# Performance work log

Measured on AMD Instinct MI355X. Metric: run time of the kernel, lower is better.

## Reference

```python
"""One layer of a hybrid autoregressive decoder trunk with parallel head groups (Hymba-style).

Input  x: (BATCH, SEQ, D_MODEL) float32.  Output: (BATCH, SEQ, D_MODEL).
Layer:  h = RMSNorm(x); ONE combined input projection whose columns are split between
  mixer A: gated DeltaNet (causal short conv on q/k/v, L2-normed q/k, per-head decay and beta,
           chunked delta rule, gated per-head RMSNorm output)
  mixer B: LongNet-style dilated sliding-window attention, (window, dilation) in
           (128,1),(512,4),(2048,16); keys gathered by stride, branch outputs merged with
           weights given by their softmax denominators; NoPE.
  concat(A, B) -> ONE output projection -> residual add;
  RMSNorm -> gated MLP with causal depthwise conv (width 3) between up-projection and SiLU gate
  -> residual add.  Final RMSNorm.
"""
import math
import jax, jax.numpy as jnp
from jax import lax

D_MODEL = 1024
BATCH = 8
SEQ = 2048
DEPTH = 1

GDN_HEADS = 4
GDN_HEAD_DIM = 128
GDN_WIDTH = GDN_HEADS * GDN_HEAD_DIM
GDN_CONV = 4
GDN_CHUNK = 64
DIL_HEADS = 8
DIL_HEAD_DIM = 64
DIL_WIDTH = DIL_HEADS * DIL_HEAD_DIM
DIL_PATTERNS = ((128, 1), (512, 4), (2048, 16))
BAND_BLOCK = 128
MIX_WIDTH = GDN_WIDTH + DIL_WIDTH
IN_COLS = 3 * GDN_WIDTH + GDN_WIDTH + 2 * GDN_HEADS + 3 * DIL_WIDTH
D_FF = 2816
FFN_CONV = 3
EPS = 1e-6


def rmsnorm(x, w):
    xf = x.astype(jnp.float32)
    y = xf * lax.rsqrt(jnp.mean(xf * xf, axis=-1, keepdims=True) + EPS)
    return (y * w.astype(jnp.float32)).astype(x.dtype)


def l2norm(x):
    return x * lax.rsqrt(jnp.sum(x * x, axis=-1, keepdims=True) + EPS)


def causal_dwconv(x, w):
    K = w.shape[0]
    S = x.shape[1]
    xp = jnp.pad(x, ((0, 0), (K - 1, 0), (0, 0)))
    out = xp[:, 0:S, :] * w[0]
    for i in range(1, K):
        out = out + xp[:, i:i + S, :] * w[i]
    return out


def gated_delta_rule(q, k, v, g, beta):
    """Chunked gated delta rule.  q,k: (B,S,H,Dk), v: (B,S,H,Dv), g (log decay), beta: (B,S,H).
    S_t = a_t (I - b_t k_t k_t^T) S_{t-1} + b_t k_t v_t^T ; o_t = S_t^T q_t  (S: Dk x Dv)."""
    B, S, H, Dk = q.shape
    Dv = v.shape[-1]
    C = GDN_CHUNK
    nc = S // C

    def chunk_vec(t):
        return t.reshape(B, nc, C, H, t.shape[-1]).transpose(1, 0, 3, 2, 4)

    def chunk_sc(t):
        return t.reshape(B, nc, C, H).transpose(1, 0, 3, 2)

    qc, kc, vc = chunk_vec(q), chunk_vec(k), chunk_vec(v)
    bc = chunk_sc(beta)
    gc = jnp.cumsum(chunk_sc(g), axis=-1)
    idx = jnp.arange(C)
    incl = idx[:, None] >= idx[None, :]
    strict = idx[:, None] > idx[None, :]
    diff = gc[..., :, None] - gc[..., None, :]
    dec_incl = jnp.where(incl, jnp.exp(jnp.where(incl, diff, 0.0)), 0.0)
    dec_strict = jnp.where(strict, dec_incl, 0.0)
    kk = jnp.einsum('nbhtd,nbhjd->nbhtj', kc, kc)
    lmat = dec_strict * kk * bc[..., None, :]
    gam = jnp.exp(gc)[..., None]
    rhs = jnp.concatenate([vc, gam * kc], axis=-1)
    sol = lax.linalg.triangular_solve(lmat, rhs, left_side=True, lower=True, unit_diagonal=True)
    u_v, w_k = sol[..., :Dv], sol[..., Dv:]
    attn = dec_incl * jnp.einsum('nbhtd,nbhjd->nbhtj', qc, kc) * bc[..., None, :]
    q_dec = gam * qc
    k_end = kc * (jnp.exp(gc[..., -1:] - gc) * bc)[..., None]
    g_end = jnp.exp(gc[..., -1])

    def step(state, xs):
        uv, wk, qd, at, ke, ge = xs
        u = uv - jnp.einsum('bhck,bhkv->bhcv', wk, state)
        o = jnp.einsum('bhck,bhkv->bhcv', qd, state) + jnp.einsum('bhcj,bhjv->bhcv', at, u)
        state = ge[..., None, None] * state + jnp.einsum('bhck,bhcv->bhkv', ke, u)
        return state, o

    s0 = jnp.zeros((B, H, Dk, Dv), jnp.float32)
    _, o = lax.scan(step, s0, (u_v, w_k, q_dec, attn, k_end, g_end))
    return o.transpose(1, 0, 3, 2, 4).reshape(B, S, H, Dv)


def band_attention(q, k, v, n_back):
    """Causal banded attention over a (strided) subsequence: query l sees keys l-n_back..l.
    q,k,v: (..., L, Dh) float32 (q pre-scaled).  Returns unnormalised num, denominator, max."""
    L, Dh = q.shape[-2], q.shape[-1]
    nb = -(-L // BAND_BLOCK)
    pad = nb * BAND_BLOCK - L
    padcfg = [(0, 0)] * (q.ndim - 2) + [(0, pad), (0, 0)]
    lead = q.shape[:-2]

    def blocks(t):
        return jnp.pad(t, padcfg).reshape(*lead, nb, BAND_BLOCK, Dh)

    qb, kb, vb = blocks(q), blocks(k), blocks(v)

    def with_prev(t):
        prev = jnp.concatenate([jnp.zeros_like(t[..., :1, :, :]), t[..., :-1, :, :]], axis=-3)
        return jnp.concatenate([prev, t], axis=-2)

    kk, vv = with_prev(kb), with_prev(vb)
    s = jnp.einsum('...nqd,...nkd->...nqk', qb, kk)
    blk = jnp.arange(nb)[:, None, None] * BAND_BLOCK
    qpos = blk + jnp.arange(BAND_BLOCK)[None, :, None]
    kpos = blk - BAND_BLOCK + jnp.arange(2 * BAND_BLOCK)[None, None, :]
    dist = qpos - kpos
    valid = (dist >= 0) & (dist <= n_back) & (kpos >= 0)
    s = jnp.where(valid, s, -jnp.inf)
    m = jnp.max(s, axis=-1)
    p = jnp.exp(s - m[..., None])
    den = jnp.sum(p, axis=-1)
    num = jnp.einsum('...nqk,...nkd->...nqd', p, vv)
    num = num.reshape(*lead, nb * BAND_BLOCK, Dh)[..., :L, :]
    den = den.reshape(*lead, nb * BAND_BLOCK)[..., :L]
    m = m.reshape(*lead, nb * BAND_BLOCK)[..., :L]
    return num, den, m


def dilated_attention(q, k, v):
    """q,k,v: (B,S,H,Dh).  Each (window, dilation) branch attends to t, t-d, ..., t-window;
    branches merged by their softmax denominators.  Returns (B,S,H*Dh) float32."""
    B, S, H, Dh = q.shape
    qf = q.astype(jnp.float32).transpose(0, 2, 1, 3) * (Dh ** -0.5)
    kf = k.astype(jnp.float32).transpose(0, 2, 1, 3)
    vf = v.astype(jnp.float32).transpose(0, 2, 1, 3)
    nums, dens, ms = [], [], []
    for window, dil in DIL_PATTERNS:
        L = S // dil

        def stride(t):
            return t.reshape(B, H, L, dil, Dh).transpose(0, 1, 3, 2, 4)

        num, den, m = band_attention(stride(qf), stride(kf), stride(vf), window // dil)
        nums.append(num.transpose(0, 1, 3, 2, 4).reshape(B, H, S, Dh))
        dens.append(den.transpose(0, 1, 3, 2).reshape(B, H, S))
        ms.append(m.transpose(0, 1, 3, 2).reshape(B, H, S))
    m_all = jnp.maximum(jnp.maximum(ms[0], ms[1]), ms[2])
    wts = [jnp.exp(mi - m_all) for mi in ms]
    num_tot = wts[0][..., None] * nums[0] + wts[1][..., None] * nums[1] + wts[2][..., None] * nums[2]
    den_tot = wts[0] * dens[0] + wts[1] * dens[1] + wts[2] * dens[2]
    out = num_tot / den_tot[..., None]
    return out.transpose(0, 2, 1, 3).reshape(B, S, H * Dh)


def hybrid_layer(x, norm1_w, w_in, conv_qkv_w, a_log, dt_bias, gdn_norm_w, w_out,
                 norm2_w, w_up, ffn_conv_w, w_down):
    B, S, _ = x.shape
    h = rmsnorm(x, norm1_w)
    proj = h @ w_in
    o1 = 3 * GDN_WIDTH
    o2 = o1 + GDN_WIDTH
    o3 = o2 + GDN_HEADS
    o4 = o3 + GDN_HEADS
    qkv_a, z_a, b_a, a_a, qkv_b = (proj[..., :o1], proj[..., o1:o2], proj[..., o2:o3],
                                   proj[..., o3:o4], proj[..., o4:])
    qkv_a = jax.nn.silu(causal_dwconv(qkv_a, conv_qkv_w)).astype(jnp.float32)
    qa = qkv_a[..., :GDN_WIDTH].reshape(B, S, GDN_HEADS, GDN_HEAD_DIM)
    ka = qkv_a[..., GDN_WIDTH:2 * GDN_WIDTH].reshape(B, S, GDN_HEADS, GDN_HEAD_DIM)
    va = qkv_a[..., 2 * GDN_WIDTH:].reshape(B, S, GDN_HEADS, GDN_HEAD_DIM)
    qa = l2norm(qa) * (GDN_HEAD_DIM ** -0.5)
    ka = l2norm(ka)
    beta = jax.nn.sigmoid(b_a.astype(jnp.float32))
    g = -jnp.exp(a_log.astype(jnp.float32)) * jax.nn.softplus(
        a_a.astype(jnp.float32) + dt_bias.astype(jnp.float32))
    o_a = gated_delta_rule(qa, ka, va, g, beta)
    z = z_a.astype(jnp.float32).reshape(B, S, GDN_HEADS, GDN_HEAD_DIM)
    o_a = (rmsnorm(o_a, gdn_norm_w) * jax.nn.silu(z)).reshape(B, S, GDN_WIDTH).astype(x.dtype)
    qb = qkv_b[..., :DIL_WIDTH].reshape(B, S, DIL_HEADS, DIL_HEAD_DIM)
    kb = qkv_b[..., DIL_WIDTH:2 * DIL_WIDTH].reshape(B, S, DIL_HEADS, DIL_HEAD_DIM)
    vb = qkv_b[..., 2 * DIL_WIDTH:].reshape(B, S, DIL_HEADS, DIL_HEAD_DIM)
    o_b = dilated_attention(qb, kb, vb).astype(x.dtype)
    x = x + jnp.concatenate([o_a, o_b], axis=-1) @ w_out
    h = rmsnorm(x, norm2_w)
    u = causal_dwconv(h @ w_up, ffn_conv_w)
    gate, up = u[..., :D_FF], u[..., D_FF:]
    x = x + (jax.nn.silu(gate) * up) @ w_down
    return x


def setup_inputs(seed: int = 0) -> dict:
    key = jax.random.key(seed)
    ks = jax.random.split(key, 14)
    f32 = jnp.float32
    x = jax.random.normal(ks[0], (BATCH, SEQ, D_MODEL), f32)
    norm1_w = 1.0 + 0.02 * jax.random.normal(ks[1], (DEPTH, D_MODEL), f32)
    w_in = jax.random.normal(ks[2], (DEPTH, D_MODEL, IN_COLS), f32) * D_MODEL ** -0.5
    conv_qkv_w = jax.random.normal(ks[3], (DEPTH, GDN_CONV, 3 * GDN_WIDTH), f32) * GDN_CONV ** -0.5
    a_log = jnp.log(jax.random.uniform(ks[4], (DEPTH, GDN_HEADS), f32, 1.0, 16.0))
    dt = jnp.exp(jax.random.uniform(ks[5], (DEPTH, GDN_HEADS), f32, math.log(1e-3), math.log(1e-1)))
    dt_bias = dt + jnp.log(-jnp.expm1(-dt))
    gdn_norm_w = 1.0 + 0.02 * jax.random.normal(ks[6], (DEPTH, GDN_HEAD_DIM), f32)
    w_out = jax.random.normal(ks[7], (DEPTH, MIX_WIDTH, D_MODEL), f32) * MIX_WIDTH ** -0.5
    norm2_w = 1.0 + 0.02 * jax.random.normal(ks[8], (DEPTH, D_MODEL), f32)
    w_up = jax.random.normal(ks[9], (DEPTH, D_MODEL, 2 * D_FF), f32) * D_MODEL ** -0.5
    ffn_conv_w = jax.random.normal(ks[10], (DEPTH, FFN_CONV, 2 * D_FF), f32) * FFN_CONV ** -0.5
    w_down = jax.random.normal(ks[11], (DEPTH, D_FF, D_MODEL), f32) * D_FF ** -0.5
    final_norm_w = 1.0 + 0.02 * jax.random.normal(ks[12], (D_MODEL,), f32)
    return {"x": x, "norm1_w": norm1_w, "w_in": w_in, "conv_qkv_w": conv_qkv_w,
            "a_log": a_log, "dt_bias": dt_bias, "gdn_norm_w": gdn_norm_w, "w_out": w_out,
            "norm2_w": norm2_w, "w_up": w_up, "ffn_conv_w": ffn_conv_w, "w_down": w_down,
            "final_norm_w": final_norm_w}


def reference(x, norm1_w, w_in, conv_qkv_w, a_log, dt_bias, gdn_norm_w, w_out,
              norm2_w, w_up, ffn_conv_w, w_down, final_norm_w):
    for l in range(DEPTH):
        x = hybrid_layer(x, norm1_w[l], w_in[l], conv_qkv_w[l], a_log[l], dt_bias[l],
                         gdn_norm_w[l], w_out[l], norm2_w[l], w_up[l], ffn_conv_w[l], w_down[l])
    return rmsnorm(x, final_norm_w)
```

## Files before the change

kernel.hip:

```cpp
#include <hip/hip_runtime.h>
#include <hip/hip_cooperative_groups.h>
#include <cstdio>
#include <cstdint>
namespace cg = cooperative_groups;
namespace pg8 {
#define PG8_LAS __attribute__((address_space(3)))
typedef unsigned short bf16_t;
typedef short bf16x8 __attribute__((ext_vector_type(8)));
typedef float f32x4 __attribute__((ext_vector_type(4)));
typedef unsigned u32x4 __attribute__((ext_vector_type(4)));
constexpr int BM = 256, BK = 64, HALF = 128, HTB = HALF * BK * 2  , STAGE_BYTES = 8 * HTB, NXCD = 8, WGM = 8;

__host__ __device__ __forceinline__ int lds_byte(int r, int c) { const int st = (r >> 4) * 2 + (c >> 5), rr = r & 15, cc = c & 31, ob = rr * 64 + cc * 2; return st * 1024 + (ob ^ (((ob >> 9) & 1) << 5)); }
__host__ __device__ __forceinline__ void stage_rc(int b, int& R, int& C) { const int st = b / 1024, sb = b % 1024, swz = sb ^ (((sb >> 9) & 1) << 5); R = (st >> 1) * 16 + swz / 64; C = (st & 1) * 32 + (swz % 64) / 2; }
__host__ __device__ __forceinline__ int perm32(int rho) { const int n = rho >> 4, i = rho & 15; return 8 * (i >> 2) + 4 * n + (i & 3); }

struct Unit { int pm, pn; };
struct Gemm { const bf16_t* A; const bf16_t* Bt; int M, N, K; };

struct StaticOrder {
    int nM, nN, nwg, G, c;
    __host__ __device__ void init(int M, int N, int G_, int c_) { nM = M / BM; nN = N / BM; nwg = nM * nN; G = G_; c = c_; }
    __host__ __device__ bool next(int i, Unit& u) const {
        const long L = (long)i * G + c; if (L >= nwg) return false;
// ... 68 lines not shown
#pragma unroll
            for (int ai = 0; ai < 2; ++ai) { const float sc = rsqrtf(ssq[u.pm * BM + ai * HALF + wr * 64 + 48 + fr] * (1.0f / 1024.0f) + RMS_EPS);
#pragma unroll
                for (int bj = 0; bj < 2; ++bj)
#pragma unroll
                    for (int n = 0; n < 2; ++n) { const f32x4 v = acc[ai][bj][3][n] * sc; *(PG8_LAS f32x4*)(halo + (((wr * 2 + ai) * 2 + (fr - 14)) * 256 + bj * 128 + cl + 4 * n)) = v;
                        if (ai == 1 && wr == 1) *(f32x4*)(YH + ((size_t)(u.pm * 22 + u.pn) * 2 + (fr - 14)) * 256 + bj * 128 + cl + 4 * n) = v; } }
        }
        asm volatile("s_waitcnt lgkmcnt(0)" ::: "memory"); __builtin_amdgcn_s_barrier(); asm volatile("" ::: "memory");
        typedef unsigned u32x2v __attribute__((ext_vector_type(2)));
#pragma unroll 1
        for (int n = 0; n < 2; ++n) {
            asm volatile("" : "+v"(fr), "+v"(fq));
            cl = wc * 32 + 8 * fq; ch = u.pn * 128 + cl;
            f32x4 w[3][2];
#pragma unroll
            for (int i = 0; i < 3; ++i)
#pragma unroll
                for (int bj = 0; bj < 2; ++bj) w[i][bj] = *(const f32x4*)(fw + (size_t)i * 5632 + bj * 2816 + ch + 4 * n);
#pragma unroll
            for (int ai = 0; ai < 2; ++ai) {
                const bool top = (ai == 0 && wr == 0);
                const int pblk = (ai == 0) ? 0 : (wr == 0 ? 2 : 1);
                f32x4 q1[2], q2[2];
#pragma unroll
                for (int bj = 0; bj < 2; ++bj) { const f32x4 pv = top ? (f32x4){0.f, 0.f, 0.f, 0.f} : *(const PG8_LAS f32x4*)(halo + ((pblk * 2 + (fr & 1)) * 256 + bj * 128 + cl + 4 * n));
#pragma unroll
                    for (int k = 0; k < 4; ++k) { q1[bj][k] = dpp_ror1(pv[k]); q2[bj][k] = dpp_ror2(pv[k]); } }
#pragma unroll
                for (int m = 0; m < 4; ++m) {
                    const int row = u.pm * BM + ai * HALF + wr * 64 + m * 16 + fr; const float sc = rsqrtf(ssq[row] * (1.0f / 1024.0f) + RMS_EPS);
                    f32x4 cu[2];
#pragma unroll
                    for (int bj = 0; bj < 2; ++bj) { const f32x4 ya = (n == 0) ? acc[ai][bj][m][0] : acc[ai][bj][m][1];
#pragma unroll
                        for (int k = 0; k < 4; ++k) { const float y = ya[k] * sc;
                            const float a1 = dpp_ror1(y), a2 = dpp_ror2(y);
                            const float p1 = (fr == 0) ? q1[bj][k] : a1, p2 = (fr < 2) ? q2[bj][k] : a2;
                            cu[bj][k] = w[2][bj][k] * y + w[1][bj][k] * p1 + w[0][bj][k] * p2; q1[bj][k] = a1; q2[bj][k] = a2; } }
                    if (top && m == 0 && fr < 2 && (u.pm & 7) != 0) {
#pragma unroll
                        for (int bj = 0; bj < 2; ++bj) *(f32x4*)(UPART + ((size_t)(u.pm * 22 + u.pn) * 2 + fr) * 256 + bj * 128 + cl + 4 * n) = cu[bj];
                    }
                    u32x2v o;
#define PG8_SG(k_) (cu[0][k_] * __builtin_amdgcn_rcpf(1.0f + __expf(-cu[0][k_])) * cu[1][k_])
                    o.x = cvt_pk_bf16(PG8_SG(0), PG8_SG(1)); o.y = cvt_pk_bf16(PG8_SG(2), PG8_SG(3));
#undef PG8_SG
                    *(u32x2v*)(ACT + (size_t)row * 2816 + ch + 4 * n) = o;
                    asm volatile("" ::: "memory");
                }
            }
        }
        asm volatile("s_waitcnt lgkmcnt(0)" ::: "memory"); __builtin_amdgcn_s_barrier(); asm volatile("" ::: "memory");
    }
};
template <class Epi, class Sched, bool ALIGN_EPI = false, bool SP2 = false>
__device__ __forceinline__ void gemm_phase(PG8_LAS unsigned char* lds, const Gemm g, const Sched& S, const Epi& E) {
    const int tid = threadIdx.x, wid = __builtin_amdgcn_readfirstlane(tid >> 6), lane = tid & 63, wr = wid >> 2, wc = wid & 3, fr = lane & 15, fq = lane >> 4;
    const int K = g.K, nt = K / BK;
    unsigned voffA[2], voffB[2];
#pragma unroll
    for (int i = 0; i < 2; ++i) { int R, C; stage_rc(tid * 16 + i * 8192, R, C); const int Rb = Epi::PERM ? ((R & ~31) + perm32(R & 31)) : R;
        voffA[i] = (unsigned)(R * K + C) * 2u; voffB[i] = (unsigned)(Rb * K + C) * 2u; }
    const size_t kstep = (size_t)(BK * 2);
    const size_t hstep = (size_t)HALF * K * 2;
    const size_t tstep = 2 * hstep;
    const unsigned ldsw = (unsigned)wid * 1024u;
    const int aoff = lds_byte(wr * 64 + fr, fq * 8), boff = lds_byte(wc * 32 + fr, fq * 8);
#define PG8_SA(b, h) (((b) * 2 + (h)) * HTB)
#define PG8_SB(b, h) ((4 + (b) * 2 + (h)) * HTB)
#define PG8_STAGE(bufoff, gbase, voff) do { _Pragma("unroll") for (int _i = 0; _i < 2; ++_i) \
        __builtin_amdgcn_global_load_lds((const unsigned*)((const char*)(gbase) + (voff)[_i]), (PG8_LAS unsigned*)(lds + (bufoff) + ldsw + _i * 8192), 16, 0, 0); } while (0)
#define PG8_LDA(dst, b, h) do { _Pragma("unroll") for (int m = 0; m < 4; ++m) _Pragma("unroll") for (int k = 0; k < 2; ++k) dst[m][k] = *(const PG8_LAS bf16x8*)(lds + PG8_SA(b, h) + aoff + m * 2048 + k * 1024); } while (0)
#define PG8_LDB(dst, b, h) do { _Pragma("unroll") for (int n = 0; n < 2; ++n) _Pragma("unroll") for (int k = 0; k < 2; ++k) dst[n][k] = *(const PG8_LAS bf16x8*)(lds + PG8_SB(b, h) + boff + n * 2048 + k * 1024); } while (0)
#define PG8_MMA(ai, bj, At, Bt) do { __builtin_amdgcn_s_setprio(1); _Pragma("unroll") for (int m = 0; m < 4; ++m) _Pragma("unroll") for (int n = 0; n < 2; ++n) _Pragma("unroll") for (int k = 0; k < 2; ++k) \
        acc[ai][bj][m][n] = __builtin_amdgcn_mfma_f32_16x16x32_bf16(Bt[n][k], At[m][k], acc[ai][bj][m][n], 0, 0, 0); __builtin_amdgcn_s_setprio(0); } while (0)
#define PG8_WAIT_V(n) asm volatile("s_waitcnt vmcnt(" #n ")" ::: "memory")
#define PG8_WAIT_L(n) asm volatile("s_waitcnt lgkmcnt(" #n ")" ::: "memory")
#define PG8_BAR __builtin_amdgcn_s_barrier()
#define PG8_SCHED __builtin_amdgcn_sched_barrier(0)
    Unit cur, nxt; int ui = 0;
    if (!S.next(0, cur)) return;
    f32x4 acc[2][2][4][2];
#pragma unroll
    for (int a = 0; a < 2; ++a)
#pragma unroll
        for (int b = 0; b < 2; ++b)
#pragma unroll
            for (int m = 0; m < 4; ++m)
#pragma unroll
                for (int n = 0; n < 2; ++n) acc[a][b][m][n] = (f32x4){0.f, 0.f, 0.f, 0.f};
    bf16x8 At[4][2], B0[2][2], B1[2][2];
    const char* cA = (const char*)g.A + (size_t)cur.pm * tstep; const char* cB = (const char*)g.Bt + (size_t)cur.pn * tstep;
    S.a_ready(cur);
    if constexpr (SP2) {
        PG8_STAGE(PG8_SB(0, 0), cB, voffB); PG8_STAGE(PG8_SB(0, 1), cB + hstep, voffB); PG8_STAGE(PG8_SA(0, 0), cA, voffA); PG8_STAGE(PG8_SA(0, 1), cA + hstep, voffA);
        if (wr == 1) PG8_BAR;
        PG8_WAIT_V(2); PG8_BAR;
        PG8_STAGE(PG8_SB(1, 0), cB + kstep, voffB); PG8_STAGE(PG8_SA(1, 0), cA + kstep, voffA); PG8_STAGE(PG8_SB(1, 1), cB + hstep + kstep, voffB);
        PG8_WAIT_V(6); PG8_BAR;
    } else {
        PG8_STAGE(PG8_SB(0, 0), cB, voffB); PG8_STAGE(PG8_SA(0, 0), cA, voffA); PG8_STAGE(PG8_SB(0, 1), cB + hstep, voffB); PG8_STAGE(PG8_SA(0, 1), cA + hstep, voffA);
        if (wr == 1) PG8_BAR;
        PG8_WAIT_V(4); PG8_BAR;
        PG8_STAGE(PG8_SB(1, 0), cB + kstep, voffB); PG8_STAGE(PG8_SA(1, 0), cA + kstep, voffA); PG8_STAGE(PG8_SB(1, 1), cB + hstep + kstep, voffB);
        PG8_WAIT_V(6); PG8_BAR;
// ... 31 lines not shown
            PG8_BAR; PG8_WAIT_L(0); PG8_MMA(0, 1, At, B1); PG8_BAR;
            PG8_LDA(At, 1, 1); PG8_STAGE(PG8_SA(1, 0), a3, voffA);
            PG8_BAR; PG8_WAIT_L(0); PG8_MMA(1, 0, At, B0); PG8_BAR; PG8_SCHED;
            PG8_STAGE(PG8_SB(1, 1), b3 + hstep, voffB);
            PG8_WAIT_V(6); PG8_BAR; PG8_MMA(1, 1, At, B1); PG8_BAR;
            }
        }
        if constexpr (ALIGN_EPI) { if (wr == 0) PG8_BAR; }
        if constexpr (!Epi::AFTER_DRAIN) { E(acc, cur, wr, wc, fr, fq); S.done(cur); }
        if (!has_next) break;
#pragma unroll
        for (int a = 0; a < 2; ++a)
#pragma unroll
            for (int b = 0; b < 2; ++b)
#pragma unroll
                for (int m = 0; m < 4; ++m)
#pragma unroll
                    for (int n = 0; n < 2; ++n) acc[a][b][m][n] = (f32x4){0.f, 0.f, 0.f, 0.f};
        cur = nxt; cA = nA; cB = nB; ++ui;
        if constexpr (ALIGN_EPI) { if (wr == 1) PG8_BAR; }
    }
    PG8_WAIT_V(0);
    if constexpr (!ALIGN_EPI) { if (wr == 0) PG8_BAR; }
    PG8_BAR;
    if constexpr (Epi::AFTER_DRAIN) { E.fused(acc, cur, wr, wc, fr, fq, lds, wid, lane); S.done(cur); }
#undef PG8_SA
#undef PG8_SB
#undef PG8_STAGE
#undef PG8_LDA
#undef PG8_LDB
#undef PG8_MMA
#undef PG8_WAIT_V
#undef PG8_WAIT_L
#undef PG8_BAR
#undef PG8_SCHED
}
}
#ifndef PG8_SP2
#define PG8_SP2 true
#endif
#ifndef PG8_ALIGN
#define PG8_ALIGN true
#endif
constexpr int NB = 8, SEQ = 2048, DM = 1024, M = NB * SEQ;
constexpr int GH = 4, GD = 128, GW = 512, AH = 8, AD = 64;
constexpr int INC = 3592, NP = 3584;
constexpr int DFF = 2816, NUP = 2 * DFF;
constexpr int PC_QA = 0, PC_KA = 512, PC_VA = 1024, PC_Z = 1536, PC_QB = 2048, PC_KB = 2560, PC_VB = 3072;
constexpr size_t MiB = 1u << 20;
constexpr size_t WS_CTL = 0, WS_AB = 1 * MiB, WS_SSQ = 1 * MiB + 768 * 1024, WS_WIN = 2 * MiB, WS_WOUT = 9 * MiB, WS_WUP = 11 * MiB, WS_WDN = 22 * MiB;
constexpr size_t WS_XN = 28 * MiB, WS_PROJ = 60 * MiB, WS_CAT = 172 * MiB, WS_OA = 204 * MiB, WS_Y = 60 * MiB, WS_ACT = 148 * MiB, WS_END = 256 * MiB;
using pg8::RMS_EPS;
constexpr size_t WS_YH = 236 * MiB, WS_UPART = 240 * MiB;
constexpr size_t WS_GE = WS_SSQ + 65536;
constexpr int GOPS_CHUNK = 57344;
constexpr int SCAN_BUF = GOPS_CHUNK + 16384;
constexpr int NWAVES = 8, NTHR = 512;
constexpr int LDS_BYTES = 155648;
#define LAS __attribute__((address_space(3)))
typedef unsigned short bf16;
typedef unsigned v4u __attribute__((ext_vector_type(4)));
typedef unsigned v2u __attribute__((ext_vector_type(2)));
typedef float f32x4 __attribute__((ext_vector_type(4)));
__device__ __forceinline__ float bf2f(unsigned b) { return __uint_as_float(b << 16); }
__device__ __forceinline__ float bflo(unsigned w) { return __uint_as_float(w << 16); }
__device__ __forceinline__ float bfhi(unsigned w) { return __uint_as_float(w & 0xffff0000u); }
__device__ __forceinline__ unsigned pk2(float lo, float hi) { return pg8::cvt_pk_bf16(lo, hi); }
__device__ __forceinline__ float wave_sum(float v) {
#pragma unroll
    for (int o = 1; o < 64; o <<= 1) v += __shfl_xor(v, o);
    return v;
}
__device__ __forceinline__ float silu_f(float x) { return x * __builtin_amdgcn_rcpf(1.0f + __expf(-x)); }
__device__ __forceinline__ float sigmoid_f(float x) { return __builtin_amdgcn_rcpf(1.0f + __expf(-x)); }
__device__ __forceinline__ float softplus_f(float x) { return x > 20.f ? x : log1pf(__expf(x)); }

struct Args { const float* in[13]; float* out; unsigned char* ws; int ph_lo, ph_hi, coop, pad; };

__device__ __forceinline__ void p0_transpose_item(const float* W, int ldw, int k0, int sn0, bf16* WT, int K, int dn0, const float* kscale, LAS float* scr, int lane) {
    float tv[32];
#pragma unroll
    for (int i = 0; i < 32; ++i) { const int kk = 2 * i + (lane >> 5); tv[i] = W[(size_t)(k0 + kk) * ldw + sn0 + (lane & 31)]; }
    if (kscale) {
#pragma unroll
        for (int i = 0; i < 32; ++i) tv[i] *= kscale[k0 + 2 * i + (lane >> 5)]; }
#pragma unroll
    for (int i = 0; i < 32; ++i) scr[(2 * i + (lane >> 5)) * 33 + (lane & 31)] = tv[i];
    asm volatile("s_waitcnt lgkmcnt(0)" ::: "memory");
    const int c = lane & 7;
#pragma unroll
    for (int j = 0; j < 4; ++j) { const int n = (lane >> 3) + 8 * j; const LAS float* s = scr + (8 * c) * 33 + n;
        v4u o; o.x = pk2(s[0 * 33], s[1 * 33]); o.y = pk2(s[2 * 33], s[3 * 33]); o.z = pk2(s[4 * 33], s[5 * 33]); o.w = pk2(s[6 * 33], s[7 * 33]);
        *(v4u*)(WT + (size_t)(dn0 + n) * K + k0 + 8 * c) = o; }
    asm volatile("s_waitcnt lgkmcnt(0)" ::: "memory");
}

__device__ __forceinline__ void p0_prologue(const Args& A, LAS unsigned char* lds, int tid, int lane, int wave) {
    const float* x = A.in[0]; const float* nw1 = A.in[1]; const float* w_in = A.in[2]; const float* w_out = A.in[7]; const float* nw2 = A.in[8];
    const float* w_up = A.in[9]; const float* w_dn = A.in[11];
    unsigned char* ws = A.ws;
    bf16* WIN = (bf16*)(ws + WS_WIN); bf16* WOUT = (bf16*)(ws + WS_WOUT); bf16* WUP = (bf16*)(ws + WS_WUP); bf16* WDN = (bf16*)(ws + WS_WDN);
    bf16* XN = (bf16*)(ws + WS_XN); float* AB = (float*)(ws + WS_AB); float* SSQ = (float*)(ws + WS_SSQ);
    LAS float* scr = (LAS float*)(lds + wave * 9216);
    LAS float* wab = (LAS float*)(lds + 73728);
    const int G = gridDim.x, gw = blockIdx.x * NWAVES + wave, NGW = G * NWAVES;
    for (int i = blockIdx.x * NTHR + tid; i < M; i += G * NTHR) SSQ[i] = 0.f;
    if (blockIdx.x == 0 && tid < 64) ((unsigned*)(ws + WS_CTL))[tid] = 0u;
    for (int idx = tid; idx < 8192; idx += NTHR) { const int k = idx >> 3, j = idx & 7; wab[j * 1024 + k] = nw1[k] * w_in[(size_t)k * INC + 2048 + j]; }
    constexpr int I_IN = 16 * (NP / 32);
    for (int it = gw; it < I_IN; it += NGW) { const int nblk = NP / 32, kb = it / nblk, nb = it % nblk, n0 = 32 * nb; p0_transpose_item(w_in, INC, 64 * kb, n0 + (n0 >= 2048 ? 8 : 0), WIN, DM, n0, nullptr, scr, lane); }
    __syncthreads();
    for (int m0 = gw; m0 < M; m0 += 2 * NGW) {
        const f32x4* nr = (const f32x4*)nw1 + lane;
        f32x4 v[2][4]; float s[2] = {0.f, 0.f};
#pragma unroll
        for (int rr = 0; rr < 2; ++rr) { const int m = min(m0 + rr * NGW, M - 1); const f32x4* xr = (const f32x4*)(x + (size_t)m * DM) + lane;
#pragma unroll
            for (int j = 0; j < 4; ++j) v[rr][j] = xr[64 * j]; }
#pragma unroll
        for (int rr = 0; rr < 2; ++rr)
#pragma unroll
            for (int j = 0; j < 4; ++j) s[rr] += (v[rr][j].x * v[rr][j].x + v[rr][j].y * v[rr][j].y) + (v[rr][j].z * v[rr][j].z + v[rr][j].w * v[rr][j].w);
#pragma unroll
        for (int rr = 0; rr < 2; ++rr) { const int m = m0 + rr * NGW; if (m >= M) break;
            const float rstd = rsqrtf(wave_sum(s[rr]) * (1.f / DM) + RMS_EPS);
            float ab[8];
#pragma unroll
            for (int q = 0; q < 8; ++q) { float a = 0.f;
#pragma unroll
                for (int j = 0; j < 4; ++j) { const f32x4 w = *(const LAS f32x4*)(wab + q * 1024 + 256 * j + 4 * lane); a += (v[rr][j].x * w.x + v[rr][j].y * w.y) + (v[rr][j].z * w.z + v[rr][j].w * w.w); }
                ab[q] = wave_sum(a) * rstd; }
            if (lane == 0) { *(f32x4*)(AB + (size_t)m * 8) = (f32x4){ab[0], ab[1], ab[2], ab[3]}; *(f32x4*)(AB + (size_t)m * 8 + 4) = (f32x4){ab[4], ab[5], ab[6], ab[7]}; }
            v2u* o8 = (v2u*)(XN + (size_t)m * DM) + lane;
#pragma unroll
            for (int j = 0; j < 4; ++j) { const f32x4 n = nr[64 * j]; v2u o; o.x = pk2(v[rr][j].x * rstd * n.x, v[rr][j].y * rstd * n.y); o.y = pk2(v[rr][j].z * rstd * n.z, v[rr][j].w * rstd * n.w); o8[64 * j] = o; }
        }
    }
}


__device__ __forceinline__ void convert_late_weights(const Args& A, LAS unsigned char* lds, int lane, int wave, int gw0, int ngw) {
    const float* w_out = A.in[7]; const float* nw2 = A.in[8]; const float* w_up = A.in[9]; const float* w_dn = A.in[11];
    bf16* WOUT = (bf16*)(A.ws + WS_WOUT); bf16* WUP = (bf16*)(A.ws + WS_WUP); bf16* WDN = (bf16*)(A.ws + WS_WDN);
    LAS float* scr = (LAS float*)(lds + wave * 9216);
    constexpr int I_OUT = 16 * 32, I_UP = 16 * (NUP / 32), I_DN = (DFF / 64) * 32;
    for (int it = gw0; it < I_OUT + I_UP + I_DN; it += ngw) {
        int r = it;
        if (r < I_OUT) { const int kb = r / 32, nb = r % 32; p0_transpose_item(w_out, DM, 64 * kb, 32 * nb, WOUT, DM, 32 * nb, nullptr, scr, lane); continue; } r -= I_OUT;
        if (r < I_UP) { const int nblk = NUP / 32, kb = r / nblk, nb = r % nblk, n0 = 32 * nb, pn = n0 >> 8, j0 = n0 & 255;
            const int s0 = (j0 < 128) ? (128 * pn + j0) : (DFF + 128 * pn + j0 - 128);
            p0_transpose_item(w_up, NUP, 64 * kb, s0, WUP, DM, n0, nw2, scr, lane); continue; } r -= I_UP;
        { const int kb = r / 32, nb = r % 32; p0_transpose_item(w_dn, DM, 64 * kb, 32 * nb, WDN, DFF, 32 * nb, nullptr, scr, lane); }
    }
}
__device__ __forceinline__ void gdn_simple(const Args& A, LAS unsigned char* lds, int tid, int lane, int wave) {
    const bf16* PROJ = (const bf16*)(A.ws + WS_PROJ); const float* AB = (const float*)(A.ws + WS_AB); float* OA = (float*)(A.ws + WS_OA);
    const float* cw = A.in[3]; const float* a_log = A.in[4]; const float* dt_bias = A.in[5];
    LAS float* qs = (LAS float*)lds; LAS float* ks = qs + 16 * 128; LAS float* vs = ks + 16 * 128; LAS float* av = vs + 16 * 128; LAS float* bv = av + 16;
    for (int task = blockIdx.x; task < NB * GH; task += gridDim.x) {
// ... 313 lines not shown
        }
#undef ATT_DEC
#undef ATT_LOAD
#undef ATT_CLS
        lA += __shfl_xor(lA, 16); lA += __shfl_xor(lA, 32); lB += __shfl_xor(lB, 16); lB += __shfl_xor(lB, 32);
        const float invA = 1.0f / lA, invB = 1.0f / lB;
        bf16* op = CAT + ((size_t)b * SEQ + tqA) * DM + GW + h * 64 + 4 * fq;
#pragma unroll
        for (int db = 0; db < 4; ++db) { v2u w; w.x = pk2(OA[db][0] * invA, OA[db][1] * invA); w.y = pk2(OA[db][2] * invA, OA[db][3] * invA); *(v2u*)(op + 16 * db) = w;
            v2u w2; w2.x = pk2(OB[db][0] * invB, OB[db][1] * invB); w2.y = pk2(OB[db][2] * invB, OB[db][3] * invB); *(v2u*)(op + 4 * DM + 16 * db) = w2; }
    }
}

__device__ __forceinline__ void attn_simple(const Args& A, int tid, int lane, int wave) {
    const bf16* PROJ = (const bf16*)(A.ws + WS_PROJ); bf16* CAT = (bf16*)(A.ws + WS_CAT);
    unsigned* ctr = (unsigned*)(A.ws + WS_CTL);
    for (;;) {
        unsigned wt_ = 0; if (lane == 0) wt_ = atomicAdd(ctr, 1u); const int wt = __builtin_amdgcn_readfirstlane(wt_);
        if (wt >= (M / 64) * AH) break;
        const int h = wt % AH, tb = wt / AH, row = tb * 64 + lane, b = row / SEQ, t = row % SEQ;
        float q[64], acc[64];
        { const v4u* qp = (const v4u*)(PROJ + (size_t)row * NP + PC_QB + h * 64);
#pragma unroll
          for (int j = 0; j < 8; ++j) { const v4u w = qp[j]; q[8 * j + 0] = bflo(w.x) * 0.125f; q[8 * j + 1] = bfhi(w.x) * 0.125f; q[8 * j + 2] = bflo(w.y) * 0.125f; q[8 * j + 3] = bfhi(w.y) * 0.125f;
              q[8 * j + 4] = bflo(w.z) * 0.125f; q[8 * j + 5] = bfhi(w.z) * 0.125f; q[8 * j + 6] = bflo(w.w) * 0.125f; q[8 * j + 7] = bfhi(w.w) * 0.125f; } }
#pragma unroll
        for (int j = 0; j < 64; ++j) acc[j] = 0.f;
        float mx = -1e30f, l = 0.f;
        for (int br = 0; br < 3; ++br) {
            const int stride = br == 0 ? 1 : (br == 1 ? 4 : 16);
            for (int i = 0; i <= 128; ++i) {
                const int tk = t - i * stride; if (tk < 0) break;
                const size_t krow = (size_t)(b * SEQ + tk) * NP;
                const v4u* kp = (const v4u*)(PROJ + krow + PC_KB + h * 64); const v4u* vp = (const v4u*)(PROJ + krow + PC_VB + h * 64);
                float s = 0.f;
#pragma unroll
                for (int j = 0; j < 8; ++j) { const v4u w = kp[j]; s += q[8 * j + 0] * bflo(w.x) + q[8 * j + 1] * bfhi(w.x) + q[8 * j + 2] * bflo(w.y) + q[8 * j + 3] * bfhi(w.y)
                                                                       + q[8 * j + 4] * bflo(w.z) + q[8 * j + 5] * bfhi(w.z) + q[8 * j + 6] * bflo(w.w) + q[8 * j + 7] * bfhi(w.w); }
                const float mn = fmaxf(mx, s), sc = __expf(mx - mn), p = __expf(s - mn); mx = mn; l = l * sc + p;
#pragma unroll
                for (int j = 0; j < 8; ++j) { const v4u w = vp[j];
                    acc[8 * j + 0] = acc[8 * j + 0] * sc + p * bflo(w.x); acc[8 * j + 1] = acc[8 * j + 1] * sc + p * bfhi(w.x); acc[8 * j + 2] = acc[8 * j + 2] * sc + p * bflo(w.y); acc[8 * j + 3] = acc[8 * j + 3] * sc + p * bfhi(w.y);
                    acc[8 * j + 4] = acc[8 * j + 4] * sc + p * bflo(w.z); acc[8 * j + 5] = acc[8 * j + 5] * sc + p * bfhi(w.z); acc[8 * j + 6] = acc[8 * j + 6] * sc + p * bflo(w.w); acc[8 * j + 7] = acc[8 * j + 7] * sc + p * bfhi(w.w); }
            }
        }
        const float inv = 1.0f / l; v4u* op = (v4u*)(CAT + (size_t)row * DM + GW + h * 64);
#pragma unroll
        for (int j = 0; j < 8; ++j) { v4u w; w.x = pk2(acc[8 * j] * inv, acc[8 * j + 1] * inv); w.y = pk2(acc[8 * j + 2] * inv, acc[8 * j + 3] * inv); w.z = pk2(acc[8 * j + 4] * inv, acc[8 * j + 5] * inv); w.w = pk2(acc[8 * j + 6] * inv, acc[8 * j + 7] * inv); op[j] = w; }
    }
}
__device__ __forceinline__ void gated_norm(const Args& A, int lane, int wave) {
    const bf16* PROJ = (const bf16*)(A.ws + WS_PROJ); bf16* CAT = (bf16*)(A.ws + WS_CAT); const float* OA = (const float*)(A.ws + WS_OA); const float* gw = A.in[6];
    const float w0 = gw[2 * lane], w1 = gw[2 * lane + 1];
    for (int wt = blockIdx.x * NWAVES + wave; wt < M * GH; wt += gridDim.x * NWAVES) {
        const int row = wt / GH, h = wt % GH;
        const float2 o = *(const float2*)(OA + (size_t)row * GW + h * 128 + 2 * lane);
        const unsigned zz = *(const unsigned*)(PROJ + (size_t)row * NP + PC_Z + h * 128 + 2 * lane);
        const float ms = wave_sum(o.x * o.x + o.y * o.y) * (1.0f / 128.0f), r = rsqrtf(ms + RMS_EPS);
        *(unsigned*)(CAT + (size_t)row * DM + h * 128 + 2 * lane) = pk2(o.x * r * w0 * silu_f(bflo(zz)), o.y * r * w1 * silu_f(bfhi(zz)));
    }
}

__device__ __forceinline__ void gated_norm_bh(const Args& A, int bh, int lane, int wave) {
    const int b = bh >> 2, h = bh & 3;
    const bf16* Zp = (const bf16*)(A.ws + WS_PROJ) + (size_t)b * SEQ * NP + PC_Z + h * 128 + 2 * lane; bf16* Cp = (bf16*)(A.ws + WS_CAT) + (size_t)b * SEQ * DM + h * 128 + 2 * lane;
    const float* Op = (const float*)(A.ws + WS_OA) + (size_t)b * SEQ * GW + h * 128 + 2 * lane; const float* gw = A.in[6];
    const float w0 = gw[2 * lane], w1 = gw[2 * lane + 1];
    __builtin_amdgcn_fence(__ATOMIC_ACQUIRE, "agent");
#pragma unroll 1
    for (int r0 = wave * 16; r0 < SEQ; r0 += NWAVES * 16) {
        float2 o[16]; unsigned zz[16];
#pragma unroll
        for (int i = 0; i < 16; ++i) { o[i] = *(const float2*)(Op + (size_t)(r0 + i) * GW); zz[i] = *(const unsigned*)(Zp + (size_t)(r0 + i) * NP); }
#pragma unroll
        for (int i = 0; i < 16; ++i) { const float ms = wave_sum(o[i].x * o[i].x + o[i].y * o[i].y) * (1.0f / 128.0f), r = rsqrtf(ms + RMS_EPS);
            *(unsigned*)(Cp + (size_t)(r0 + i) * DM) = pk2(o[i].x * r * w0 * silu_f(bflo(zz[i])), o[i].y * r * w1 * silu_f(bfhi(zz[i]))); }
    }
}
__device__ __forceinline__ void ffn_conv_half(const Args& A, int half, int tid) {
    const bf16* Y = (const bf16*)(A.ws + WS_Y); bf16* ACT = (bf16*)(A.ws + WS_ACT); const float* fw = A.in[10];
    constexpr int HC = DFF / 2;
    for (size_t it = (size_t)blockIdx.x * NTHR + tid; it < (size_t)M * (HC / 8); it += (size_t)gridDim.x * NTHR) {
        const int row = (int)(it / (HC / 8)), g8 = (int)(it % (HC / 8)), cl = g8 * 8, pn = cl >> 7, j = cl & 127, t = row % SEQ, ch = half * HC + cl;
        float ga[8], ua[8];
#pragma unroll
        for (int e = 0; e < 8; ++e) { ga[e] = 0.f; ua[e] = 0.f; }
#pragma unroll
        for (int i = 0; i < 3; ++i) { const int ts = t - 2 + i; if (ts < 0) continue;
            const bf16* yr = Y + (size_t)(row - 2 + i) * DFF + 256 * pn + j; const v4u g = *(const v4u*)yr, u = *(const v4u*)(yr + 128);
            const f32x4 wg0 = *(const f32x4*)(fw + i * NUP + ch), wg1 = *(const f32x4*)(fw + i * NUP + ch + 4), wu0 = *(const f32x4*)(fw + i * NUP + DFF + ch), wu1 = *(const f32x4*)(fw + i * NUP + DFF + ch + 4);
            ga[0] += wg0.x * bflo(g.x); ga[1] += wg0.y * bfhi(g.x); ga[2] += wg0.z * bflo(g.y); ga[3] += wg0.w * bfhi(g.y); ga[4] += wg1.x * bflo(g.z); ga[5] += wg1.y * bfhi(g.z); ga[6] += wg1.z * bflo(g.w); ga[7] += wg1.w * bfhi(g.w);
            ua[0] += wu0.x * bflo(u.x); ua[1] += wu0.y * bfhi(u.x); ua[2] += wu0.z * bflo(u.y); ua[3] += wu0.w * bfhi(u.y); ua[4] += wu1.x * bflo(u.z); ua[5] += wu1.y * bfhi(u.z); ua[6] += wu1.z * bflo(u.w); ua[7] += wu1.w * bfhi(u.w); }
        v4u o; o.x = pk2(silu_f(ga[0]) * ua[0], silu_f(ga[1]) * ua[1]); o.y = pk2(silu_f(ga[2]) * ua[2], silu_f(ga[3]) * ua[3]); o.z = pk2(silu_f(ga[4]) * ua[4], silu_f(ga[5]) * ua[5]); o.w = pk2(silu_f(ga[6]) * ua[6], silu_f(ga[7]) * ua[7]);
        *(v4u*)(ACT + (size_t)row * DFF + ch) = o;
    }
}

__device__ __forceinline__ void ffn_fixup(const Args& A, int tid) {
    const float* YH = (const float*)(A.ws + WS_YH); const float* UP = (const float*)(A.ws + WS_UPART); bf16* ACT = (bf16*)(A.ws + WS_ACT); const float* fw = A.in[10];
    for (int it = blockIdx.x * NTHR + tid; it < 64 * 22 * 2 * 128; it += gridDim.x * NTHR) {
        const int c = it & 127, r = (it >> 7) & 1, tile = it >> 8, pm = tile / 22, pn = tile % 22; if ((pm & 7) == 0) continue;
        const int ch = pn * 128 + c; const float* up = UP + ((size_t)tile * 2 + r) * 256; const float* yh = YH + (size_t)((pm - 1) * 22 + pn) * 2 * 256;
        float g = up[c], u = up[128 + c];
        const float wg0 = fw[ch], wg1 = fw[5632 + ch], wu0 = fw[2816 + ch], wu1 = fw[5632 + 2816 + ch];
        if (r == 0) { g += wg0 * yh[c] + wg1 * yh[256 + c]; u += wu0 * yh[128 + c] + wu1 * yh[256 + 128 + c]; }
        else { g += wg0 * yh[256 + c]; u += wu0 * yh[256 + 128 + c]; }
        ACT[(size_t)(pm * 256 + r) * DFF + ch] = (bf16)(pk2(silu_f(g) * u, 0.f) & 0xffffu);
    }
}
__device__ __forceinline__ void final_norm(const Args& A, int lane, int wave) {
    float* out = A.out; const f32x4* nr = (const f32x4*)A.in[12] + lane;
    const int gw = blockIdx.x * NWAVES + wave, NGW = gridDim.x * NWAVES;
// ... 34 lines not shown
struct XcdBarrier {
    unsigned* bar; unsigned x;
    volatile LAS unsigned* st;
};

__device__ __forceinline__ XcdBarrier xcd_barrier_post(unsigned* bar, volatile LAS unsigned* st) {
    XcdBarrier b; b.bar = bar; b.x = xb_xcc_id(); b.st = st;
    if (threadIdx.x == 0) (void)xb_add(&bar[XB_XCNT(b.x)], 1u);
    return b;
}
__device__ __forceinline__ void xcd_barrier_complete(unsigned* bar, unsigned x, unsigned& nloc, unsigned& nx) {
    const unsigned G = gridDim.x * gridDim.y * gridDim.z;
    unsigned sum, cnt, mine, sp = 0u;
    for (;;) {
        sum = 0u; cnt = 0u; mine = 0u;
#pragma unroll
        for (unsigned j = 0; j < 16; ++j) { const unsigned c = xb_ld(&bar[XB_XCNT(j)]); sum += c; cnt += (c > 0u) ? 1u : 0u; mine = (j == x) ? c : mine; }
        if (sum == G) break;
        __builtin_amdgcn_s_sleep(1);
        if ((++sp & 255u) == 0u) { if (xb_ld(&bar[XB_TMO])) break; if (sp > XB_SPIN_CAP) { atomicAdd(&bar[XB_TMO], 1u); break; } }
    }
    nloc = mine > 0u ? mine : 1u; nx = cnt > 0u ? cnt : 1u;
}

__device__ __forceinline__ void xcd_barrier(const XcdBarrier& b) {
    asm volatile("s_waitcnt vmcnt(0)" ::: "memory");
    __syncthreads();
    if (threadIdx.x == 0) {
        unsigned* bar = b.bar;
        __builtin_amdgcn_s_waitcnt(0);
        unsigned nloc = b.st[0], nx = b.st[1];
        if (nloc == 0u) { xcd_barrier_complete(bar, b.x, nloc, nx); b.st[0] = nloc; b.st[1] = nx; }
        const unsigned old = xb_add(&bar[XB_XSUB(b.x)], 1u);
        const unsigned gen = old / nloc;
        if (old + 1u == (gen + 1u) * nloc) {
            __builtin_amdgcn_fence(__ATOMIC_RELEASE, "agent");
            asm volatile("s_waitcnt vmcnt(0)" ::: "memory");
            const unsigned og = xb_add(&bar[XB_TOP], 1u);
            const unsigned tg = og / nx;
            if (og + 1u == (tg + 1u) * nx) xb_add(&bar[XB_TOPGEN], 1u);
            else XB_SPIN(xb_ld(&bar[XB_TOPGEN]) == tg, bar);
            __builtin_amdgcn_fence(__ATOMIC_ACQUIRE, "agent");
            xb_add(&bar[XB_XGEN(b.x)], 1u);
            asm volatile("s_waitcnt vmcnt(0)" ::: "memory");
        } else {
            XB_SPIN(xb_ld(&bar[XB_XGEN(b.x)]) == gen, bar);
            __builtin_amdgcn_fence(__ATOMIC_ACQUIRE, "agent");
            asm volatile("s_waitcnt vmcnt(0)" ::: "memory");
        }
    }
    __syncthreads();
}

constexpr int N_PHASES = 9;
__global__ void __launch_bounds__(NTHR, 2) mk_fwd(Args args) {
    extern __shared__ __attribute__((aligned(16))) unsigned char lds_raw[];
    LAS unsigned char* lds = (LAS unsigned char*)lds_raw;
    const int tid = threadIdx.x, lane = tid & 63, wave = __builtin_amdgcn_readfirstlane(tid >> 6);
    const int lo = args.ph_lo, hi = args.ph_hi;
    unsigned char* ws = args.ws;
    bf16* WIN = (bf16*)(ws + WS_WIN); bf16* WOUT = (bf16*)(ws + WS_WOUT); bf16* WUP = (bf16*)(ws + WS_WUP); bf16* WDN = (bf16*)(ws + WS_WDN);
    bf16* XN = (bf16*)(ws + WS_XN); bf16* PROJ = (bf16*)(ws + WS_PROJ); bf16* CAT = (bf16*)(ws + WS_CAT); bf16* Y = (bf16*)(ws + WS_Y); bf16* ACT = (bf16*)(ws + WS_ACT);
    float* SSQ = (float*)(ws + WS_SSQ);
#define IN(k) (lo <= (k) && (k) < hi)
#define SEAM(k) do { if (IN(k) && IN((k) + 1)) { if ((k) == 0) cg::this_grid().sync(); else xcd_barrier(bar); } } while (0)
    { volatile LAS unsigned* st = (volatile LAS unsigned*)(lds + LDS_BYTES - 64); if (tid < 2) st[tid] = 0u; }
    __syncthreads();
    XcdBarrier bar = xcd_barrier_post((unsigned*)(ws + WS_CTL) + 4096, (volatile LAS unsigned*)(lds + LDS_BYTES - 64));
    if (IN(0)) { p0_prologue(args, lds, tid, lane, wave); } SEAM(0);
    if (IN(1)) { pg8::Gemm g{XN, WIN, M, NP, DM}; pg8::StaticOrder S; S.init(M, NP, gridDim.x, blockIdx.x); pg8::EpiBf16S E{PROJ, NP, nullptr};
        pg8::gemm_phase<pg8::EpiBf16S, pg8::StaticOrder, PG8_ALIGN, PG8_SP2>(lds, g, S, E);
        { pg8::Unit u4; const bool idle4 = !S.next(3, u4); const int G = gridDim.x, nidle = (G == 256) ? 128 : G;
          if (G != 256) convert_late_weights(args, lds, lane, wave, blockIdx.x * NWAVES + wave, G * NWAVES);
          else if (idle4) convert_late_weights(args, lds, lane, wave, (blockIdx.x - 128) * NWAVES + wave, nidle * NWAVES); } } SEAM(1);
    if (IN(2)) { gdn_prep(args, lds, tid, lane, wave); } SEAM(2);
    if (IN(3)) { if (blockIdx.x < NB * GH) { gdn_scan(args, lds, blockIdx.x, tid, lane, wave); gated_norm_bh(args, blockIdx.x, lane, wave); } attn_fast(args, lds, lane, wave); } SEAM(3);
    if (IN(4)) { pg8::Gemm g{CAT, WOUT, M, DM, DM}; pg8::StaticOrder S; S.init(M, DM, gridDim.x, blockIdx.x); pg8::EpiResid E{args.in[0], args.out, XN, SSQ, DM};
        pg8::gemm_phase<pg8::EpiResid, pg8::StaticOrder, PG8_ALIGN, PG8_SP2>(lds, g, S, E); } SEAM(4);
    if (IN(5)) { pg8::Gemm g{XN, WUP, M, NUP, DM}; pg8::StaticOrder S; S.init(M, NUP, gridDim.x, blockIdx.x);
        static_assert(pg8::EpiConvGate::CG_SSQ == WS_SSQ && pg8::EpiConvGate::CG_ACT == WS_ACT && pg8::EpiConvGate::CG_YH == WS_YH && pg8::EpiConvGate::CG_UPART == WS_UPART, "d_ws map");
        pg8::EpiConvGate E{ws, args.in[10], lds};
        pg8::gemm_phase<pg8::EpiConvGate, pg8::StaticOrder, true, PG8_SP2>(lds, g, S, E); } SEAM(5);
    if (IN(6)) { ffn_fixup(args, tid); } SEAM(6);
    if (IN(7)) { pg8::Gemm g{ACT, WDN, M, DM, DFF}; pg8::StaticOrder S; S.init(M, DM, gridDim.x, blockIdx.x); pg8::EpiResid E{args.out, args.out, nullptr, nullptr, DM};
        pg8::gemm_phase<pg8::EpiResid, pg8::StaticOrder, PG8_ALIGN, PG8_SP2>(lds, g, S, E); } SEAM(7);
    if (IN(8)) { final_norm(args, lane, wave); }
#undef IN
#undef SEAM
}

#ifndef MK_ONE_LAUNCH
#define MK_ONE_LAUNCH 1
#endif
extern "C" void kernel_launch(void* const* d_in, const int* in_sizes, int n_in, void* d_out, int out_size, void* d_ws, size_t ws_size, hipStream_t stream) {
    static int grid = 0;
    if (grid == 0) {
        if (n_in != 13 || out_size != M * DM || ws_size < WS_END) { fprintf(stderr, "kernel_launch: unexpected shapes n_in %d out %d ws %zu\n", n_in, out_size, ws_size); grid = -1; return; }
        int dev = 0, cus = 0, per_cu = 0;
        hipGetDevice(&dev); hipDeviceGetAttribute(&cus, hipDeviceAttributeMultiprocessorCount, dev);
        hipFuncSetAttribute((const void*)mk_fwd, hipFuncAttributeMaxDynamicSharedMemorySize, LDS_BYTES);
        hipOccupancyMaxActiveBlocksPerMultiprocessor(&per_cu, (const void*)mk_fwd, NTHR, LDS_BYTES);
        (void)hipGetLastError();
        if (per_cu < 1) { fprintf(stderr, "kernel_launch: occupancy query says %d blocks per CU\n", per_cu); per_cu = 1; }
        grid = cus;
    }
    if (grid < 0) return;
    if (hipMemsetAsync((char*)d_ws + WS_CTL, 0, 65536, stream) != hipSuccess) { fprintf(stderr, "kernel_launch: memset failed\n"); return; }
    Args a{};
    for (int i = 0; i < 13; ++i) a.in[i] = (const float*)d_in[i];
    a.out = (float*)d_out; a.ws = (unsigned char*)d_ws;
#if MK_ONE_LAUNCH
    a.ph_lo = 0; a.ph_hi = N_PHASES; a.coop = 1;
    void* kargs[] = {&a};
    hipError_t e = hipLaunchCooperativeKernel((const void*)mk_fwd, dim3(grid), dim3(NTHR), kargs, LDS_BYTES, stream);
    if (e != hipSuccess) fprintf(stderr, "cooperative launch failed: %s (grid %d)\n", hipGetErrorString(e), grid);
#else
    for (int p = 0; p < N_PHASES; ++p) { a.ph_lo = p; a.ph_hi = p + 1; a.coop = 0; hipLaunchKernelGGL(mk_fwd, dim3(grid), dim3(NTHR), LDS_BYTES, stream, a); }
#endif
}
```

Before: 839.3 us.

## Fuse final RMSNorm into down-projection epilogue and batch gated-norm loads

Removes the separate final-norm phase by folding it into the down-projection GEMM epilogue. Each tile adds the residual, atomically accumulates per-row sum of squares, waits on a per-row-block counter until all four column tiles have contributed, then normalizes and writes. This only runs at grid 256. The gated per-head norm moves out of the per-(batch,head) scan blocks into a grid-wide pass after an XCD barrier, with eight loads batched per wave to hide latency. The change trades a phase seam for spin-waits, and co-residency of all four column tiles of a row block is assumed, with a bounded timeout as a fallback.

```diff
diff --git a/kernel.hip b/kernel.hip
--- a/kernel.hip
+++ b/kernel.hip
@@ -144,6 +144,56 @@
             }
         }
         asm volatile("s_waitcnt lgkmcnt(0)" ::: "memory"); __builtin_amdgcn_s_barrier(); asm volatile("" ::: "memory");
+    }
+};
+
+struct EpiResidNorm {
+    static constexpr bool PERM = false, AFTER_DRAIN = false;
+    const float* base; float* out; float* ssq2; unsigned* cnt; const float* fnw; int ldc;
+    __device__ __forceinline__ void operator()(f32x4 (&acc)[2][2][4][2], const Unit& u, int wr, int wc, int fr, int fq) const {
+        const int col0 = u.pn * BM + wc * 32 + 4 * fq;
+#pragma unroll
+        for (int ai = 0; ai < 2; ++ai) {
+            f32x4 bv[4][2][2];
+#pragma unroll
+            for (int m = 0; m < 4; ++m) { const size_t off = (size_t)(u.pm * BM + ai * HALF + wr * 64 + m * 16 + fr) * ldc + col0;
+#pragma unroll
+                for (int bj = 0; bj < 2; ++bj)
+#pragma unroll
+                    for (int n = 0; n < 2; ++n) bv[m][bj][n] = *(const f32x4*)(base + off + bj * HALF + n * 16); }
+#pragma unroll
+            for (int m = 0; m < 4; ++m) { const int row = u.pm * BM + ai * HALF + wr * 64 + m * 16 + fr; float s = 0.f;
+#pragma unroll
+                for (int bj = 0; bj < 2; ++bj)
+#pragma unroll
+                    for (int n = 0; n < 2; ++n) { const f32x4 v = acc[ai][bj][m][n] + bv[m][bj][n]; acc[ai][bj][m][n] = v; s += (v[0] * v[0] + v[1] * v[1]) + (v[2] * v[2] + v[3] * v[3]); }
+                s += __shfl_xor(s, 16); s += __shfl_xor(s, 32);
+                if (fq == 0) (void)__hip_atomic_fetch_add(ssq2 + row, s, __ATOMIC_RELAXED, __HIP_MEMORY_SCOPE_AGENT); }
+            asm volatile("" ::: "memory");
+        }
+        asm volatile("s_waitcnt vmcnt(0)" ::: "memory"); __builtin_amdgcn_s_barrier(); asm volatile("" ::: "memory");
+        if (wr == 0 && wc == 0 && fr == 0 && fq == 0) {
+            __builtin_amdgcn_fence(__ATOMIC_RELEASE, "agent"); asm volatile("s_waitcnt vmcnt(0)" ::: "memory");
+            (void)__hip_atomic_fetch_add(cnt + 16 * u.pm, 1u, __ATOMIC_RELAXED, __HIP_MEMORY_SCOPE_AGENT);
+            unsigned sp = 0;
+            while (__hip_atomic_load(cnt + 16 * u.pm, __ATOMIC_RELAXED, __HIP_MEMORY_SCOPE_AGENT) < 4u) { __builtin_amdgcn_s_sleep(1); if (++sp > (1u << 22)) break; }
+            __builtin_amdgcn_fence(__ATOMIC_ACQUIRE, "agent"); asm volatile("s_waitcnt vmcnt(0)" ::: "memory");
+        }
+        __builtin_amdgcn_s_barrier(); asm volatile("" ::: "memory");
+        f32x4 nw[2][2];
+#pragma unroll
+        for (int bj = 0; bj < 2; ++bj)
+#pragma unroll
+            for (int n = 0; n < 2; ++n) nw[bj][n] = *(const f32x4*)(fnw + col0 + bj * HALF + n * 16);
+#pragma unroll
+        for (int ai = 0; ai < 2; ++ai)
+#pragma unroll
+            for (int m = 0; m < 4; ++m) { const int row = u.pm * BM + ai * HALF + wr * 64 + m * 16 + fr; const size_t off = (size_t)row * ldc + col0;
+                const float rstd = rsqrtf(__hip_atomic_load(ssq2 + row, __ATOMIC_RELAXED, __HIP_MEMORY_SCOPE_AGENT) * (1.0f / 1024.0f) + RMS_EPS);
+#pragma unroll
+                for (int bj = 0; bj < 2; ++bj)
+#pragma unroll
+                    for (int n = 0; n < 2; ++n) { const f32x4 v = acc[ai][bj][m][n]; *(f32x4*)(out + off + bj * HALF + n * 16) = (f32x4){v[0] * rstd * nw[bj][n][0], v[1] * rstd * nw[bj][n][1], v[2] * rstd * nw[bj][n][2], v[3] * rstd * nw[bj][n][3]}; } }
     }
 };
 template <class Epi, class Sched, bool ALIGN_EPI = false, bool SP2 = false>
@@ -281,6 +331,7 @@
 constexpr size_t WS_XN = 28 * MiB, WS_PROJ = 60 * MiB, WS_CAT = 172 * MiB, WS_OA = 204 * MiB, WS_Y = 60 * MiB, WS_ACT = 148 * MiB, WS_END = 256 * MiB;
 using pg8::RMS_EPS;
 constexpr size_t WS_YH = 236 * MiB, WS_UPART = 240 * MiB;
+constexpr size_t WS_SSQ2 = WS_SSQ + 131072;
 constexpr size_t WS_GE = WS_SSQ + 65536;
 constexpr int GOPS_CHUNK = 57344;
 constexpr int SCAN_BUF = GOPS_CHUNK + 16384;
@@ -333,7 +384,7 @@
     LAS float* scr = (LAS float*)(lds + wave * 9216);
     LAS float* wab = (LAS float*)(lds + 73728);
     const int G = gridDim.x, gw = blockIdx.x * NWAVES + wave, NGW = G * NWAVES;
-    for (int i = blockIdx.x * NTHR + tid; i < M; i += G * NTHR) SSQ[i] = 0.f;
+    for (int i = blockIdx.x * NTHR + tid; i < M; i += G * NTHR) { SSQ[i] = 0.f; ((float*)(ws + WS_SSQ2))[i] = 0.f; }
     if (blockIdx.x == 0 && tid < 64) ((unsigned*)(ws + WS_CTL))[tid] = 0u;
     for (int idx = tid; idx < 8192; idx += NTHR) { const int k = idx >> 3, j = idx & 7; wab[j * 1024 + k] = nw1[k] * w_in[(size_t)k * INC + 2048 + j]; }
     constexpr int I_IN = 16 * (NP / 32);
@@ -753,12 +804,16 @@
 __device__ __forceinline__ void gated_norm(const Args& A, int lane, int wave) {
     const bf16* PROJ = (const bf16*)(A.ws + WS_PROJ); bf16* CAT = (bf16*)(A.ws + WS_CAT); const float* OA = (const float*)(A.ws + WS_OA); const float* gw = A.in[6];
     const float w0 = gw[2 * lane], w1 = gw[2 * lane + 1];
-    for (int wt = blockIdx.x * NWAVES + wave; wt < M * GH; wt += gridDim.x * NWAVES) {
-        const int row = wt / GH, h = wt % GH;
-        const float2 o = *(const float2*)(OA + (size_t)row * GW + h * 128 + 2 * lane);
-        const unsigned zz = *(const unsigned*)(PROJ + (size_t)row * NP + PC_Z + h * 128 + 2 * lane);
-        const float ms = wave_sum(o.x * o.x + o.y * o.y) * (1.0f / 128.0f), r = rsqrtf(ms + RMS_EPS);
-        *(unsigned*)(CAT + (size_t)row * DM + h * 128 + 2 * lane) = pk2(o.x * r * w0 * silu_f(bflo(zz)), o.y * r * w1 * silu_f(bfhi(zz)));
+    const int gwv = blockIdx.x * NWAVES + wave, NGW = gridDim.x * NWAVES;
+    for (int wt0 = gwv; wt0 < M * GH; wt0 += 8 * NGW) {
+        float2 o[8]; unsigned zz[8];
+#pragma unroll
+        for (int i = 0; i < 8; ++i) { const int wt = min(wt0 + i * NGW, M * GH - 1), row = wt / GH, h = wt % GH;
+            o[i] = *(const float2*)(OA + (size_t)row * GW + h * 128 + 2 * lane); zz[i] = *(const unsigned*)(PROJ + (size_t)row * NP + PC_Z + h * 128 + 2 * lane); }
+#pragma unroll
+        for (int i = 0; i < 8; ++i) { const int wt = wt0 + i * NGW; if (wt >= M * GH) break; const int row = wt / GH, h = wt % GH;
+            const float ms = wave_sum(o[i].x * o[i].x + o[i].y * o[i].y) * (1.0f / 128.0f), r = rsqrtf(ms + RMS_EPS);
+            *(unsigned*)(CAT + (size_t)row * DM + h * 128 + 2 * lane) = pk2(o[i].x * r * w0 * silu_f(bflo(zz[i])), o[i].y * r * w1 * silu_f(bfhi(zz[i]))); }
     }
 }
 
@@ -899,7 +954,7 @@
     __syncthreads();
 }
 
-constexpr int N_PHASES = 9;
+constexpr int N_PHASES = 8;
 __global__ void __launch_bounds__(NTHR, 2) mk_fwd(Args args) {
     extern __shared__ __attribute__((aligned(16))) unsigned char lds_raw[];
     LAS unsigned char* lds = (LAS unsigned char*)lds_raw;
@@ -921,7 +976,7 @@
           if (G != 256) convert_late_weights(args, lds, lane, wave, blockIdx.x * NWAVES + wave, G * NWAVES);
           else if (idle4) convert_late_weights(args, lds, lane, wave, (blockIdx.x - 128) * NWAVES + wave, nidle * NWAVES); } } SEAM(1);
     if (IN(2)) { gdn_prep(args, lds, tid, lane, wave); } SEAM(2);
-    if (IN(3)) { if (blockIdx.x < NB * GH) { gdn_scan(args, lds, blockIdx.x, tid, lane, wave); gated_norm_bh(args, blockIdx.x, lane, wave); } attn_fast(args, lds, lane, wave); } SEAM(3);
+    if (IN(3)) { if (blockIdx.x < NB * GH) gdn_scan(args, lds, blockIdx.x, tid, lane, wave); attn_fast(args, lds, lane, wave); xcd_barrier(bar); gated_norm(args, lane, wave); } SEAM(3);
     if (IN(4)) { pg8::Gemm g{CAT, WOUT, M, DM, DM}; pg8::StaticOrder S; S.init(M, DM, gridDim.x, blockIdx.x); pg8::EpiResid E{args.in[0], args.out, XN, SSQ, DM};
         pg8::gemm_phase<pg8::EpiResid, pg8::StaticOrder, PG8_ALIGN, PG8_SP2>(lds, g, S, E); } SEAM(4);
     if (IN(5)) { pg8::Gemm g{XN, WUP, M, NUP, DM}; pg8::StaticOrder S; S.init(M, NUP, gridDim.x, blockIdx.x);
@@ -929,9 +984,15 @@
         pg8::EpiConvGate E{ws, args.in[10], lds};
         pg8::gemm_phase<pg8::EpiConvGate, pg8::StaticOrder, true, PG8_SP2>(lds, g, S, E); } SEAM(5);
     if (IN(6)) { ffn_fixup(args, tid); } SEAM(6);
-    if (IN(7)) { pg8::Gemm g{ACT, WDN, M, DM, DFF}; pg8::StaticOrder S; S.init(M, DM, gridDim.x, blockIdx.x); pg8::EpiResid E{args.out, args.out, nullptr, nullptr, DM};
-        pg8::gemm_phase<pg8::EpiResid, pg8::StaticOrder, PG8_ALIGN, PG8_SP2>(lds, g, S, E); } SEAM(7);
-    if (IN(8)) { final_norm(args, lane, wave); }
+    if (IN(7)) { pg8::Gemm g{ACT, WDN, M, DM, DFF}; pg8::StaticOrder S; S.init(M, DM, gridDim.x, blockIdx.x);
+        if (gridDim.x == 256) {
+            pg8::EpiResidNorm E{args.out, args.out, (float*)(ws + WS_SSQ2), (unsigned*)(ws + WS_CTL) + 2048, args.in[12], DM};
+            pg8::gemm_phase<pg8::EpiResidNorm, pg8::StaticOrder, true, PG8_SP2>(lds, g, S, E);
+        } else {
+            pg8::EpiResid E{args.out, args.out, nullptr, nullptr, DM};
+            pg8::gemm_phase<pg8::EpiResid, pg8::StaticOrder, PG8_ALIGN, PG8_SP2>(lds, g, S, E);
+            xcd_barrier(bar); final_norm(args, lane, wave);
+        } }
 #undef IN
 #undef SEAM
 }
```

Measured after the change: 827.8 us. About the same (-1.4%).
